# Optimization experiments

Measured on AMD Instinct MI355X. Metric: run time of the kernel, lower is better.

## Reference

```python
"""Hybrid bidirectional encoder trunk: DEPTH interleaved pre-RMSNorm residual layers.
Layer i uses token mixer (i mod 3) alone:
  A = dense bidirectional grouped-query attention with per-head RMS-normalised q/k and
      2-D axial rotary positions (row = t // GRID_W, column = t % GRID_W), swept in 128-query blocks;
  B = LongNet-style mixture of centred dilated sliding windows (head groups with (window, dilation)
      = (128,1), (512,4), (2048,16)), keys gathered by stride, ALiBi distance penalty, group outputs
      weighted by their softmax denominators;
  C = +-128 windowed grouped-query attention with ALiBi and a learned per-head sink logit, banded blocks.
Every layer is followed by a squared-ReLU MLP (hidden 4*D_MODEL). One final RMSNorm.
Input x: (BATCH, SEQ, D_MODEL) float32. Output: (BATCH, SEQ, D_MODEL).
"""
import jax
import jax.numpy as jnp
from jax import lax

D_MODEL = 1024
BATCH = 8
SEQ = 4096
DEPTH = 4

N_MIXERS = 3
HEAD_DIM = 64
BLOCK_Q = 128
GRID_W = 64
RMS_EPS = 1e-6
D_FF = 4 * D_MODEL
A_HEADS = D_MODEL // HEAD_DIM
A_KV_HEADS = A_HEADS // 4
ROPE_THETA = 10000.0
B_GROUPS = ((128, 1), (512, 4), (2048, 16))
B_HEADS_PER_GROUP = 6
B_KV_PER_GROUP = 2
C_HEADS = D_MODEL // HEAD_DIM
C_KV_HEADS = C_HEADS // 4
C_WINDOW = 128


def rmsnorm(x, gain):
    xf = x.astype(jnp.float32)
    y = xf * lax.rsqrt(jnp.mean(xf * xf, axis=-1, keepdims=True) + RMS_EPS)
    return (y * gain.astype(jnp.float32)).astype(x.dtype)


def alibi_slopes(n_heads):
    return 2.0 ** (-8.0 * jnp.arange(1, n_heads + 1, dtype=jnp.float32) / n_heads)


def stack_blocks(y, batch, seq):
    y = jnp.moveaxis(y, 0, 1)
    return y.reshape((batch, seq) + y.shape[3:])


def axial_rope_angles(seq):
    rows = seq // GRID_W
    row = jnp.repeat(jnp.arange(rows, dtype=jnp.float32), GRID_W)
    col = jnp.tile(jnp.arange(GRID_W, dtype=jnp.float32), rows)
    axis_dim = HEAD_DIM // 2
    inv_freq = ROPE_THETA ** (-jnp.arange(0, axis_dim, 2, dtype=jnp.float32) / axis_dim)
    return row[:, None] * inv_freq, col[:, None] * inv_freq


def rotate(x, ang):
    shape = (ang.shape[0],) + (1,) * (x.ndim - 3) + (ang.shape[1],)
    cos = jnp.cos(ang).reshape(shape).astype(x.dtype)
    sin = jnp.sin(ang).reshape(shape).astype(x.dtype)
    x1, x2 = jnp.split(x, 2, axis=-1)
    return jnp.concatenate([x1 * cos - x2 * sin, x2 * cos + x1 * sin], axis=-1)


def axial_rope(x, ang_row, ang_col):
    half = HEAD_DIM // 2
    return jnp.concatenate([rotate(x[..., :half], ang_row), rotate(x[..., half:], ang_col)], axis=-1)


def mixer_a(h, w_qkv, q_gain, k_gain, w_o):
    b, s, _ = h.shape
    rep = A_HEADS // A_KV_HEADS
    qkv = h @ w_qkv
    q, k, v = jnp.split(qkv, [A_HEADS * HEAD_DIM, (A_HEADS + A_KV_HEADS) * HEAD_DIM], axis=-1)
    q = rmsnorm(q.reshape(b, s, A_KV_HEADS, rep, HEAD_DIM), q_gain)
    k = rmsnorm(k.reshape(b, s, A_KV_HEADS, HEAD_DIM), k_gain)
    v = v.reshape(b, s, A_KV_HEADS, HEAD_DIM)
    ang_row, ang_col = axial_rope_angles(s)
    q = axial_rope(q, ang_row, ang_col) * (HEAD_DIM ** -0.5)
    k = axial_rope(k, ang_row, ang_col)

    def block(i):
        qb = lax.dynamic_slice_in_dim(q, i * BLOCK_Q, BLOCK_Q, axis=1)
        sc = jnp.einsum('bqhgd,bkhd->bhgqk', qb, k).astype(jnp.float32)
        p = jax.nn.softmax(sc, axis=-1).astype(v.dtype)
        o = jnp.einsum('bhgqk,bkhd->bqhgd', p, v)
        return o.reshape(b, BLOCK_Q, A_HEADS * HEAD_DIM)

    o = stack_blocks(lax.map(block, jnp.arange(s // BLOCK_Q)), b, s)
    return o @ w_o


def mixer_b(h, w_qkv, w_o):
    b, s, _ = h.shape
    n_g = len(B_GROUPS)
    rep = B_HEADS_PER_GROUP // B_KV_PER_GROUP
    nq = n_g * B_HEADS_PER_GROUP * HEAD_DIM
    nk = n_g * B_KV_PER_GROUP * HEAD_DIM
    qkv = h @ w_qkv
    q, k, v = jnp.split(qkv, [nq, nq + nk], axis=-1)
    q = q.reshape(b, s, n_g, B_KV_PER_GROUP, rep, HEAD_DIM) * (HEAD_DIM ** -0.5)
    k = k.reshape(b, s, n_g, B_KV_PER_GROUP, HEAD_DIM)
    v = v.reshape(b, s, n_g, B_KV_PER_GROUP, HEAD_DIM)
    slopes = alibi_slopes(n_g * B_HEADS_PER_GROUP).reshape(n_g, B_KV_PER_GROUP, rep)
    outs, lses = [], []
    for g, (window, dil) in enumerate(B_GROUPS):
        n_side = (window // 2) // dil
        offs = jnp.arange(-n_side, n_side + 1) * dil
        bias = -slopes[g][:, :, None, None] * jnp.abs(offs).astype(jnp.float32)
        qg, kg, vg = q[:, :, g], k[:, :, g], v[:, :, g]

        def block(i, qg=qg, kg=kg, vg=vg, offs=offs, bias=bias):
            start = i * BLOCK_Q
            idx = start + jnp.arange(BLOCK_Q)[:, None] + offs[None, :]
            valid = (idx >= 0) & (idx < s)
            idx = jnp.clip(idx, 0, s - 1)
            kb = jnp.take(kg, idx, axis=1)
            vb = jnp.take(vg, idx, axis=1)
            qb = lax.dynamic_slice_in_dim(qg, start, BLOCK_Q, axis=1)
            sc = jnp.einsum('bqhgd,bqnhd->bhgqn', qb, kb).astype(jnp.float32) + bias
            sc = jnp.where(valid, sc, -jnp.inf)
            m = jnp.max(sc, axis=-1, keepdims=True)
            p = jnp.exp(sc - m)
            den = jnp.sum(p, axis=-1, keepdims=True)
            o = jnp.einsum('bhgqn,bqnhd->bqhgd', (p / den).astype(vb.dtype), vb)
            lse = (m + jnp.log(den))[..., 0].transpose(0, 3, 1, 2)
            return o, lse

        o_g, lse_g = lax.map(block, jnp.arange(s // BLOCK_Q))
        outs.append(stack_blocks(o_g, b, s))
        lses.append(stack_blocks(lse_g, b, s))
    alpha = jax.nn.softmax(jnp.stack(lses, axis=2), axis=2)
    o = jnp.stack(outs, axis=2) * alpha[..., None].astype(h.dtype)
    return o.reshape(b, s, nq) @ w_o


def mixer_c(h, w_qkv, sinks, w_o):
    b, s, _ = h.shape
    rep = C_HEADS // C_KV_HEADS
    span = BLOCK_Q + 2 * C_WINDOW
    qkv = h @ w_qkv
    q, k, v = jnp.split(qkv, [C_HEADS * HEAD_DIM, (C_HEADS + C_KV_HEADS) * HEAD_DIM], axis=-1)
    q = q.reshape(b, s, C_KV_HEADS, rep, HEAD_DIM) * (HEAD_DIM ** -0.5)
    pad = ((0, 0), (C_WINDOW, C_WINDOW), (0, 0), (0, 0))
    kp = jnp.pad(k.reshape(b, s, C_KV_HEADS, HEAD_DIM), pad)
    vp = jnp.pad(v.reshape(b, s, C_KV_HEADS, HEAD_DIM), pad)
    slopes = alibi_slopes(C_HEADS).reshape(C_KV_HEADS, rep)[:, :, None, None]
    sink = sinks.astype(jnp.float32).reshape(1, C_KV_HEADS, rep, 1, 1)

    def block(i):
        start = i * BLOCK_Q
        qb = lax.dynamic_slice_in_dim(q, start, BLOCK_Q, axis=1)
        kb = lax.dynamic_slice_in_dim(kp, start, span, axis=1)
        vb = lax.dynamic_slice_in_dim(vp, start, span, axis=1)
        tq = start + jnp.arange(BLOCK_Q)
        tk = start - C_WINDOW + jnp.arange(span)
        dist = jnp.abs(tk[None, :] - tq[:, None])
        valid = (dist <= C_WINDOW) & (tk[None, :] >= 0) & (tk[None, :] < s)
        sc = jnp.einsum('bqhgd,bkhd->bhgqk', qb, kb).astype(jnp.float32)
        sc = jnp.where(valid, sc - slopes * dist.astype(jnp.float32), -jnp.inf)
        logits = jnp.concatenate([sc, jnp.broadcast_to(sink, sc.shape[:-1] + (1,))], axis=-1)
        p = jax.nn.softmax(logits, axis=-1)[..., :-1].astype(vb.dtype)
        o = jnp.einsum('bhgqk,bkhd->bqhgd', p, vb)
        return o.reshape(b, BLOCK_Q, C_HEADS * HEAD_DIM)

    o = stack_blocks(lax.map(block, jnp.arange(s // BLOCK_Q)), b, s)
    return o @ w_o


def squared_relu_mlp(h, w1, w2):
    u = jax.nn.relu(h @ w1)
    return (u * u) @ w2


def setup_inputs(seed: int = 0) -> dict:
    key = jax.random.key(seed)
    ks = iter(jax.random.split(key, 32))
    kinds = [i % N_MIXERS for i in range(DEPTH)]
    n_a, n_b, n_c = kinds.count(0), kinds.count(1), kinds.count(2)

    def dense(k, shape):
        return jax.random.normal(k, shape, jnp.float32) * (shape[-2] ** -0.5)

    def gain(k, shape):
        return 1.0 + 0.05 * jax.random.normal(k, shape, jnp.float32)

    a_cols = (A_HEADS + 2 * A_KV_HEADS) * HEAD_DIM
    b_q = len(B_GROUPS) * B_HEADS_PER_GROUP * HEAD_DIM
    b_cols = b_q + 2 * len(B_GROUPS) * B_KV_PER_GROUP * HEAD_DIM
    c_cols = (C_HEADS + 2 * C_KV_HEADS) * HEAD_DIM
    return {
        "x": jax.random.normal(next(ks), (BATCH, SEQ, D_MODEL), jnp.float32),
        "attn_norm": gain(next(ks), (DEPTH, D_MODEL)),
        "mlp_norm": gain(next(ks), (DEPTH, D_MODEL)),
        "a_w_qkv": dense(next(ks), (n_a, D_MODEL, a_cols)),
        "a_q_gain": gain(next(ks), (n_a, HEAD_DIM)),
        "a_k_gain": gain(next(ks), (n_a, HEAD_DIM)),
        "a_w_o": dense(next(ks), (n_a, A_HEADS * HEAD_DIM, D_MODEL)),
        "b_w_qkv": dense(next(ks), (n_b, D_MODEL, b_cols)),
        "b_w_o": dense(next(ks), (n_b, b_q, D_MODEL)),
        "c_w_qkv": dense(next(ks), (n_c, D_MODEL, c_cols)),
        "c_sinks": 0.5 * jax.random.normal(next(ks), (n_c, C_HEADS), jnp.float32),
        "c_w_o": dense(next(ks), (n_c, C_HEADS * HEAD_DIM, D_MODEL)),
        "mlp_w1": dense(next(ks), (DEPTH, D_MODEL, D_FF)),
        "mlp_w2": dense(next(ks), (DEPTH, D_FF, D_MODEL)),
        "final_norm": gain(next(ks), (D_MODEL,)),
    }


def reference(x, attn_norm, mlp_norm, a_w_qkv, a_q_gain, a_k_gain, a_w_o, b_w_qkv, b_w_o,
              c_w_qkv, c_sinks, c_w_o, mlp_w1, mlp_w2, final_norm):
    h = x
    used = [0, 0, 0]
    for layer in range(DEPTH):
        kind = layer % N_MIXERS
        j = used[kind]
        used[kind] += 1
        hn = rmsnorm(h, attn_norm[layer])
        if kind == 0:
            mix = mixer_a(hn, a_w_qkv[j], a_q_gain[j], a_k_gain[j], a_w_o[j])
        elif kind == 1:
            mix = mixer_b(hn, b_w_qkv[j], b_w_o[j])
        else:
            mix = mixer_c(hn, c_w_qkv[j], c_sinks[j], c_w_o[j])
        h = h + mix
        h = h + squared_relu_mlp(rmsnorm(h, mlp_norm[layer]), mlp_w1[layer], mlp_w2[layer])
    return rmsnorm(h, final_norm)
```

## Files before the change

### kernel.hip

```cpp
#include <hip/hip_runtime.h>
#include <hip/hip_cooperative_groups.h>
#include <cstdio>
#include <cstdint>
namespace cg = cooperative_groups;

namespace pg8 {
#define PG8_LAS __attribute__((address_space(3)))
typedef unsigned short bf16_t;
typedef short bf16x8 __attribute__((ext_vector_type(8)));
typedef float f32x4 __attribute__((ext_vector_type(4)));
typedef unsigned u32x4 __attribute__((ext_vector_type(4)));
constexpr int BM = 256, BK = 64, HALF = 128, HTB = HALF * BK * 2  , STAGE_BYTES = 8 * HTB, NXCD = 8, WGM = 8;

__host__ __device__ __forceinline__ int lds_byte(int r, int c) { const int st = (r >> 4) * 2 + (c >> 5), rr = r & 15, cc = c & 31, ob = rr * 64 + cc * 2; return st * 1024 + (ob ^ (((ob >> 9) & 1) << 5)); }
__host__ __device__ __forceinline__ void stage_rc(int b, int& R, int& C) { const int st = b / 1024, sb = b % 1024, swz = sb ^ (((sb >> 9) & 1) << 5); R = (st >> 1) * 16 + swz / 64; C = (st & 1) * 32 + (swz % 64) / 2; }
__host__ __device__ __forceinline__ int perm32(int rho) { const int n = rho >> 4, i = rho & 15; return 8 * (i >> 2) + 4 * n + (i & 3); }

struct Unit { int pm, pn; };
struct Gemm { const bf16_t* A; const bf16_t* Bt; int M, N, K; };

struct StaticOrder {
    int nM, nN, nwg, G, c;
    __host__ __device__ void init(int M, int N, int G_, int c_) { nM = M / BM; nN = N / BM; nwg = nM * nN; G = G_; c = c_; }
    __host__ __device__ bool next(int i, Unit& u) const {
// ... 38 lines not shown

template <int KIND> struct EpiQKV {
    static constexpr bool PERM = true, AFTER_DRAIN = false;
    unsigned char* ws; PG8_LAS unsigned char* lds; int ja; mutable int cnt;
    __device__ __forceinline__ void operator()(const f32x4 (&acc)[2][2][4][2], const Unit& u, int wr, int wc, int fr, int fq) const {
        asm volatile("" : "+v"(fr), "+v"(fq));
        asm volatile("" : "+s"(wr), "+s"(wc));
        constexpr int NQH = (KIND == 1) ? 18 : 16, NKH = (KIND == 1) ? 6 : 4;
        const int hcol = 4 * u.pn + wc;
        int type, hh;
        if (hcol < NQH) { type = 0; hh = hcol; } else if (hcol < NQH + NKH) { type = 1; hh = hcol - NQH; } else if (hcol < NQH + 2 * NKH) { type = 2; hh = hcol - NQH - NKH; } else { ++cnt; return; }
        const PG8_LAS float* ss = (const PG8_LAS float*)(lds + LDS_RSTD) + 256 * cnt;
        ++cnt;
        const PG8_LAS f32x4* rope = (const PG8_LAS f32x4*)(lds + LDS_ROPE);
        float gn[2][8];
        if (KIND == 0) {
            const PG8_LAS float* gsrc = (const PG8_LAS float*)(lds + LDS_GAIN) + ja * 128 + ((type == 0) ? 0 : 64);
            if (type < 2) {
#pragma unroll
                for (int bj = 0; bj < 2; ++bj)
#pragma unroll
                    for (int n = 0; n < 2; ++n)
#pragma unroll
                        for (int j = 0; j < 4; ++j) gn[bj][n * 4 + j] = gsrc[32 * bj + 16 * n + 4 * fq + j];
            }
        }
        int hin = hh, g = 0;
        if (KIND == 1) { if (type == 0) { g = hh / 6; hin = hh - 6 * g; } else { g = hh >> 1; hin = hh & 1; } }
        if (KIND == 1 && g == 1) body<2>(acc, u, wr, wc, fr, fq, type, hin, g, ss, rope, gn);
        else if (KIND == 1 && g == 2) body<4>(acc, u, wr, wc, fr, fq, type, hin, g, ss, rope, gn);
        else body<0>(acc, u, wr, wc, fr, fq, type, hin, g, ss, rope, gn);
    }
    template <int gsh> __device__ __forceinline__ void body(const f32x4 (&acc)[2][2][4][2], const Unit& u, int wr, int wc, int fr, int fq, int type, int hin, int g, const PG8_LAS float* ss, const PG8_LAS f32x4* rope, const float (&gn)[2][8]) const {
#pragma unroll
        for (int ai = 0; ai < 2; ++ai)
#pragma unroll
            for (int m = 0; m < 4; ++m) {
                int frl = fr; asm volatile("" : "+v"(frl));
                const int row = u.pm * BM + ai * HALF + wr * 64 + m * 16 + frl;
                const int b = row >> 12, t = row & (SEQ - 1);
                const float rstd = ss[ai * HALF + wr * 64 + m * 16 + frl];
                float v[2][8];
#pragma unroll
                for (int bj = 0; bj < 2; ++bj)
#pragma unroll
                    for (int n = 0; n < 2; ++n)
#pragma unroll
                        for (int j = 0; j < 4; ++j) v[bj][n * 4 + j] = acc[ai][bj][m][n][j] * rstd;
                if (KIND == 0 && type < 2) {
                    float s2 = 0.f;
#pragma unroll
                    for (int bj = 0; bj < 2; ++bj)
#pragma unroll
                        for (int e = 0; e < 8; ++e) s2 += v[bj][e] * v[bj][e];
                    s2 += __shfl_xor(s2, 16); s2 += __shfl_xor(s2, 32);
                    const float r = __builtin_amdgcn_rsqf(s2 * (1.0f / 64.0f) + RMS_EPS);
#pragma unroll
                    for (int bj = 0; bj < 2; ++bj)
#pragma unroll
                        for (int e = 0; e < 8; ++e) v[bj][e] *= r * gn[bj][e];
#pragma unroll
                    for (int bj = 0; bj < 2; ++bj) {
                        const int pos = (bj == 0) ? (t >> 6) : (t & 63);
                        const f32x4 cs0 = rope[(pos * 16 + 4 * fq) >> 1], cs1 = rope[((pos * 16 + 4 * fq) >> 1) + 1];
                        const float cc[4] = {cs0[0], cs0[2], cs1[0], cs1[2]}, sn[4] = {cs0[1], cs0[3], cs1[1], cs1[3]};
#pragma unroll
                        for (int j = 0; j < 4; ++j) {
                            const float x1 = v[bj][j], x2 = v[bj][4 + j];
                            v[bj][j] = x1 * cc[j] - x2 * sn[j]; v[bj][4 + j] = x2 * cc[j] + x1 * sn[j];
                        }
                    }
                }
                if (type == 0) {
#pragma unroll
                    for (int bj = 0; bj < 2; ++bj)
#pragma unroll
                        for (int e = 0; e < 8; ++e) v[bj][e] *= QSCALE;
                }
                const int dmask = (1 << gsh) - 1;
                const int vb = (b << gsh) + (t & dmask), idx = t >> gsh, lsh = 12 - gsh;
                if (type < 2) {
                    const int nh = (type == 0) ? ((KIND == 1) ? 6 : 16) : ((KIND == 1) ? 2 : 4);
                    unsigned char* base = ws + ((type == 0) ? WS_Q : WS_K) + ((KIND == 1) ? (size_t)g * ((size_t)NBATCH * nh * SEQ * 128) : 0);
                    const unsigned off = ((unsigned)(((vb * nh + hin) << lsh) + idx) * 64u + 8u * fq) * 2u;
#pragma unroll
                    for (int bj = 0; bj < 2; ++bj) {
                        u32x4 w; w.x = cvt_pk_bf16(v[bj][0], v[bj][1]); w.y = cvt_pk_bf16(v[bj][2], v[bj][3]); w.z = cvt_pk_bf16(v[bj][4], v[bj][5]); w.w = cvt_pk_bf16(v[bj][6], v[bj][7]);
                        *(u32x4*)(base + off + 64 * bj) = w;
                    }
                } else {
                    const int nh = (KIND == 1) ? 2 : 4;
                    unsigned char* base = ws + WS_VT + ((KIND == 1) ? (size_t)g * ((size_t)NBATCH * nh * SEQ * 128) : 0);
                    unsigned off = ((unsigned)((((vb * nh + hin) * 64 + 8 * fq) << lsh) + perm_key(idx))) * 2u;
                    const unsigned dstep = 2u << lsh;
#pragma unroll
                    for (int bj = 0; bj < 2; ++bj) {
#pragma unroll
                        for (int e = 0; e < 8; ++e) {
                            const unsigned pk = cvt_pk_bf16(v[bj][e], 0.f);
                            *(bf16_t*)(base + off) = (bf16_t)(pk & 0xffffu);
                            off += dstep;
                        }
                        off += 24u * dstep;
                    }
                }
                __builtin_amdgcn_sched_barrier(0);
            }
    }
};

struct EpiRes {
    static constexpr bool PERM = true, AFTER_DRAIN = false;
    bf16_t* hb; float* ssout;
    __device__ __forceinline__ void operator()(const f32x4 (&acc)[2][2][4][2], const Unit& u, int wr, int wc, int fr, int fq) const {
        asm volatile("" : "+v"(fr), "+v"(fq));
        const unsigned o0 = (unsigned)((u.pm * BM + wr * 64 + fr) * DM + u.pn * BM + wc * 32 + 8 * fq);
        u32x4 hv[2][2];
#pragma unroll
        for (int bj = 0; bj < 2; ++bj) hv[0][bj] = *(const u32x4*)((const char*)hb + (o0 + bj * HALF) * 2u);
#pragma unroll
        for (int it = 0; it < 8; ++it) {
            const int ai = it >> 2, m = it & 3, cur = it & 1, nxt = cur ^ 1;
            if (it + 1 < 8) {
                const int ai2 = (it + 1) >> 2, m2 = (it + 1) & 3;
                const unsigned o2 = o0 + (unsigned)((ai2 * HALF + m2 * 16) * DM);
#pragma unroll
                for (int bj = 0; bj < 2; ++bj) hv[nxt][bj] = *(const u32x4*)((const char*)hb + (o2 + bj * HALF) * 2u);
            }
            const unsigned o1 = o0 + (unsigned)((ai * HALF + m * 16) * DM);
            float q = 0.f;
#pragma unroll
            for (int bj = 0; bj < 2; ++bj) {
                const unsigned o = o1 + bj * HALF;
                const u32x4 hw = hv[cur][bj];
                f32x4 v0, v1;
                v0[0] = __builtin_bit_cast(float, hw.x << 16); v0[1] = __builtin_bit_cast(float, hw.x & 0xffff0000u); v0[2] = __builtin_bit_cast(float, hw.y << 16); v0[3] = __builtin_bit_cast(float, hw.y & 0xffff0000u);
                v1[0] = __builtin_bit_cast(float, hw.z << 16); v1[1] = __builtin_bit_cast(float, hw.z & 0xffff0000u); v1[2] = __builtin_bit_cast(float, hw.w << 16); v1[3] = __builtin_bit_cast(float, hw.w & 0xffff0000u);
                v0 = v0 + acc[ai][bj][m][0]; v1 = v1 + acc[ai][bj][m][1];
                u32x4 w; w.x = cvt_pk_bf16(v0[0], v0[1]); w.y = cvt_pk_bf16(v0[2], v0[3]); w.z = cvt_pk_bf16(v1[0], v1[1]); w.w = cvt_pk_bf16(v1[2], v1[3]);
                *(u32x4*)((char*)hb + o * 2u) = w;
                q += (v0[0] * v0[0] + v0[1] * v0[1]) + (v0[2] * v0[2] + v0[3] * v0[3]) + (v1[0] * v1[0] + v1[1] * v1[1]) + (v1[2] * v1[2] + v1[3] * v1[3]);
            }
            q += __shfl_xor(q, 16); q += __shfl_xor(q, 32);
            const int row = u.pm * BM + ai * HALF + wr * 64 + m * 16 + fr;
            if (fq == 0) ssout[(size_t)row * 16 + u.pn * 4 + wc] = q;
        }
    }
};

struct EpiMlp1 {
    static constexpr bool PERM = true, AFTER_DRAIN = false;
    PG8_LAS unsigned char* lds; bf16_t* U; mutable int cnt;
    __device__ __forceinline__ void operator()(const f32x4 (&acc)[2][2][4][2], const Unit& u, int wr, int wc, int fr, int fq) const {
        const PG8_LAS float* ss = (const PG8_LAS float*)(lds + LDS_RSTD) + 256 * cnt;
        ++cnt;
#pragma unroll
        for (int ai = 0; ai < 2; ++ai)
#pragma unroll
            for (int m = 0; m < 4; ++m) {
                const int row = u.pm * BM + ai * HALF + wr * 64 + m * 16 + fr;
                const float rstd = ss[ai * HALF + wr * 64 + m * 16 + fr];
#pragma unroll
                for (int bj = 0; bj < 2; ++bj) {
                    f32x4 v0 = acc[ai][bj][m][0] * rstd, v1 = acc[ai][bj][m][1] * rstd;
#pragma unroll
                    for (int j = 0; j < 4; ++j) { const float a = fmaxf(v0[j], 0.f), c = fmaxf(v1[j], 0.f); v0[j] = a * a; v1[j] = c * c; }
                    u32x4 w; w.x = cvt_pk_bf16(v0[0], v0[1]); w.y = cvt_pk_bf16(v0[2], v0[3]); w.z = cvt_pk_bf16(v1[0], v1[1]); w.w = cvt_pk_bf16(v1[2], v1[3]);
                    *(u32x4*)((char*)U + (unsigned)(row * DFF + u.pn * BM + bj * HALF + wc * 32 + 8 * fq) * 2u) = w;
                }
            }
    }
};
template <class Epi, class Sched, bool ALIGN_EPI = false, bool SP2 = false>
__device__ __forceinline__ void gemm_phase(PG8_LAS unsigned char* lds, const Gemm g, const Sched& S, const Epi& E) {
    int tid_ = threadIdx.x; asm volatile("" : "+v"(tid_));
    const int tid = tid_, wid = __builtin_amdgcn_readfirstlane(tid >> 6), lane = tid & 63, wr = wid >> 2, wc = wid & 3, fr = lane & 15, fq = lane >> 4;
    const int K = g.K, nt = K / BK;
    unsigned voffA[2], voffB[2];
#pragma unroll
    for (int i = 0; i < 2; ++i) { int R, C; stage_rc(tid * 16 + i * 8192, R, C); const int Rb = Epi::PERM ? ((R & ~31) + perm32(R & 31)) : R;
        voffA[i] = (unsigned)(R * K + C) * 2u; voffB[i] = (unsigned)(Rb * K + C) * 2u; }
    const size_t kstep = (size_t)(BK * 2);
    const size_t hstep = (size_t)HALF * K * 2;
    const size_t tstep = 2 * hstep;
    const unsigned ldsw = (unsigned)wid * 1024u;
    const int aoff = lds_byte(wr * 64 + fr, fq * 8), boff = lds_byte(wc * 32 + fr, fq * 8);
// ... 352 lines not shown
        const int qw = qb * 512 + 64 * wave;
        bf16x8 qf[NQ][4];
#pragma unroll
        for (int j = 0; j < NQ; ++j) {
            const bf16_t* qp = Qg + ((size_t)(vb * 16 + hq) * SEQ + qw + 32 * j + r32) * 64 + 8 * hi;
#pragma unroll
            for (int s = 0; s < 4; ++s) qf[j][s] = *(const bf16x8*)(qp + 16 * s);
        }
        const char* kbu = (const char*)(Kg + (size_t)(vb * 4 + kvh) * SEQ * 64);
        const char* vbu = (const char*)(Vg + (size_t)(vb * 4 + kvh) * 64 * SEQ);
        const unsigned kof = (unsigned)tid * 16u, vof = (unsigned)(srow * SEQ + schunk * 8) * 2u;
        float lsum[NQ]; f32x16 oacc[NQ][2]; bf16x8 pfp[NQ][2][2];
#pragma unroll
        for (int j = 0; j < NQ; ++j) {
            lsum[j] = 0.f;
#pragma unroll
            for (int i = 0; i < 16; ++i) { oacc[j][0][i] = 0.f; oacc[j][1][i] = 0.f; }
#pragma unroll
            for (int kb = 0; kb < 2; ++kb)
#pragma unroll
                for (int hh = 0; hh < 2; ++hh) pfp[j][kb][hh] = (bf16x8){0, 0, 0, 0, 0, 0, 0, 0};
        }
        u32x4 kreg = *(const u32x4*)(kbu + kof), vreg = *(const u32x4*)(vbu + vof);
        *(LAS u32x4*)(lds + sdst) = kreg; *(LAS u32x4*)(lds + VRING + sdst) = vreg;
        __syncthreads();
        int vprev = VRING + 2 * AT_TILEB, vcur = VRING, vnext = VRING + AT_TILEB;
        f32x16 sB[NQ];
#pragma unroll
        for (int j = 0; j < NQ; ++j)
#pragma unroll
            for (int i = 0; i < 16; ++i) sB[j][i] = NEG_BIG;
#pragma unroll 1
        for (int kt = 0; kt < NT; ++kt) {
            const int tn = (kt + 1 < NT) ? kt + 1 : kt;
            kreg = *(const u32x4*)(kbu + (size_t)tn * 8192 + kof);
            vreg = *(const u32x4*)(vbu + (size_t)tn * 128 + vof);
            const LAS unsigned char* kl = lds + (kt & 1) * AT_TILEB;
            const LAS unsigned char* vl = lds + vprev;
#define AF_QK(dst, kb) do { _Pragma("unroll") for (int j = 0; j < NQ; ++j) _Pragma("unroll") for (int i = 0; i < 16; ++i) dst[j][i] = 0.f; \
            _Pragma("unroll") for (int s = 0; s < 4; ++s) { const bf16x8 kf = *(const LAS bf16x8*)(kl + (32 * (kb) + r32) * AT_ROWB + (2 * s + hi) * 16); \
                _Pragma("unroll") for (int j = 0; j < NQ; ++j) dst[j] = __builtin_amdgcn_mfma_f32_32x32x16_bf16(kf, qf[j][s], dst[j], 0, 0, 0); } } while (0)
#define AF_PV(kb) do { _Pragma("unroll") for (int hh = 0; hh < 2; ++hh) _Pragma("unroll") for (int db = 0; db < 2; ++db) { \
            const bf16x8 vf = *(const LAS bf16x8*)(vl + (32 * db + r32) * AT_ROWB + (2 * (2 * (kb) + hh) + hi) * 16); \
            _Pragma("unroll") for (int j = 0; j < NQ; ++j) oacc[j][db] = __builtin_amdgcn_mfma_f32_32x32x16_bf16(vf, pfp[j][kb][hh], oacc[j][db], 0, 0, 0); } } while (0)
#define AF_EXP(src, kb) do { _Pragma("unroll") for (int j = 0; j < NQ; ++j) { float ps = 0.f; \
            _Pragma("unroll") for (int i = 0; i < 16; ++i) { const float pv = __builtin_amdgcn_exp2f(src[j][i]); src[j][i] = pv; ps += pv; } \
            lsum[j] += ps; \
            _Pragma("unroll") for (int hh = 0; hh < 2; ++hh) { u32x4 w; w.x = cvtpk_s(src[j][8 * hh + 0], src[j][8 * hh + 1]); w.y = cvtpk_s(src[j][8 * hh + 2], src[j][8 * hh + 3]); \
                w.z = cvtpk_s(src[j][8 * hh + 4], src[j][8 * hh + 5]); w.w = cvtpk_s(src[j][8 * hh + 6], src[j][8 * hh + 7]); pfp[j][kb][hh] = __builtin_bit_cast(bf16x8, w); } } } while (0)
#define AF_SCHED() do { _Pragma("unroll") for (int q_ = 0; q_ < 16; ++q_) { __builtin_amdgcn_sched_group_barrier(0x008, 1, 0); __builtin_amdgcn_sched_group_barrier(0x400, 2, 0); \
            __builtin_amdgcn_sched_group_barrier(0x002, 3, 0); __builtin_amdgcn_sched_group_barrier(0x100, 1, 0); } } while (0)
            f32x16 sA[NQ];
            AF_QK(sA, 0); AF_PV(0); AF_EXP(sB, 1);
            AF_SCHED();
            AF_QK(sB, 1); AF_PV(1); AF_EXP(sA, 0);
            AF_SCHED();
            *(LAS u32x4*)(lds + ((kt + 1) & 1) * AT_TILEB + sdst) = kreg; *(LAS u32x4*)(lds + vnext + sdst) = vreg;
            { const int tmp = vprev; vprev = vcur; vcur = vnext; vnext = tmp; }
            __syncthreads();
        }
        {
            const LAS unsigned char* vl = lds + vprev;
            AF_EXP(sB, 1);
            AF_PV(0); AF_PV(1);
        }
        __syncthreads();
#pragma unroll
        for (int j = 0; j < NQ; ++j) {
            const float ltot = lsum[j] + __shfl_xor(lsum[j], 32);
            const float inv = 1.0f / ltot;
            const int row = vb * SEQ + qw + 32 * j + r32;
            bf16_t* op = Og + (size_t)row * 1024 + hq * 64 + 4 * hi;
#pragma unroll
            for (int db = 0; db < 2; ++db)
#pragma unroll
                for (int q4 = 0; q4 < 4; ++q4) {
                    u32x2 w; w.x = cvtpk_s(oacc[j][db][4 * q4 + 0] * inv, oacc[j][db][4 * q4 + 1] * inv); w.y = cvtpk_s(oacc[j][db][4 * q4 + 2] * inv, oacc[j][db][4 * q4 + 3] * inv);
                    *(u32x2*)(op + 32 * db + 8 * q4) = w;
                }
        }
    }
}

__device__ __forceinline__ void mixb_fix(bf16_t* Og, const float* LSE, int gw, int NGW, int lane) {
    asm volatile("" : "+v"(lane));
    for (int m = gw; m < MTOK; m += NGW) {
        const float* ls = LSE + (size_t)m * 18;
#pragma unroll
        for (int c3 = 0; c3 < 3; ++c3) {
            const int c = lane + 64 * c3;
            if (c < 144) {
                const int head = c >> 3, g = head / 6, kr = head - 6 * g;
                const float l0 = ls[kr], l1 = ls[6 + kr], l2 = ls[12 + kr];
                const float mx = fmaxf(l0, fmaxf(l1, l2));
                const float e0 = exp2f(l0 - mx), e1 = exp2f(l1 - mx), e2 = exp2f(l2 - mx);
                const float a = ((g == 0) ? e0 : (g == 1) ? e1 : e2) / (e0 + e1 + e2);
                u32x4* pp = (u32x4*)(Og + (size_t)m * 1152) + c;
                u32x4 w = *pp;
                unsigned ww[4] = {w.x, w.y, w.z, w.w};
#pragma unroll
                for (int k = 0; k < 4; ++k) { const float f0 = __builtin_bit_cast(float, ww[k] << 16) * a, f1 = __builtin_bit_cast(float, ww[k] & 0xffff0000u) * a; ww[k] = cvt_pk_bf16(f0, f1); }
                w.x = ww[0]; w.y = ww[1]; w.z = ww[2]; w.w = ww[3];
                *pp = w;
            }
        }
    }
}

#define XB_TMO      128
#define XB_XCNT(j)  (256  + 64 * (j))
#define XB_XSUB(j)  (1280 + 64 * (j))
#define XB_XGEN(j)  (2304 + 64 * (j))
#define XB_TOP      3328
#define XB_TOPGEN   3392
#define XCD_BAR_WORDS 3456
#define XB_SPIN_CAP (1u << 18)

__device__ __forceinline__ unsigned xb_ld(unsigned* p)              { return __hip_atomic_load(p, __ATOMIC_RELAXED, __HIP_MEMORY_SCOPE_AGENT); }
__device__ __forceinline__ unsigned xb_add(unsigned* p, unsigned v) { return __hip_atomic_fetch_add(p, v, __ATOMIC_RELAXED, __HIP_MEMORY_SCOPE_AGENT); }
__device__ __forceinline__ unsigned xb_xcc_id() { return (unsigned)__builtin_amdgcn_s_getreg((3 << 11) | 20) & 0xFu; }
#define XB_SPIN(cond, bar) do { unsigned _sp = 0; while (cond) { __builtin_amdgcn_s_sleep(1); \
    if ((++_sp & 255u) == 0u) { if (xb_ld(&(bar)[XB_TMO])) break; if (_sp > XB_SPIN_CAP) { atomicAdd(&(bar)[XB_TMO], 1u); break; } } } } while (0)

struct XcdBarrier {
    unsigned* bar; unsigned x;
    volatile LAS unsigned* st;
};

__device__ __forceinline__ XcdBarrier xcd_barrier_post(unsigned* bar, volatile LAS unsigned* st) {
    XcdBarrier b; b.bar = bar; b.x = xb_xcc_id(); b.st = st;
    if (threadIdx.x == 0) (void)xb_add(&bar[XB_XCNT(b.x)], 1u);
    return b;
}
__device__ __forceinline__ void xcd_barrier_complete(unsigned* bar, unsigned x, unsigned& nloc, unsigned& nx) {
    const unsigned G = gridDim.x * gridDim.y * gridDim.z;
    unsigned sum, cnt, mine, sp = 0u;
    for (;;) {
        sum = 0u; cnt = 0u; mine = 0u;
#pragma unroll
        for (unsigned j = 0; j < 16; ++j) { const unsigned c = xb_ld(&bar[XB_XCNT(j)]); sum += c; cnt += (c > 0u) ? 1u : 0u; mine = (j == x) ? c : mine; }
        if (sum == G) break;
        __builtin_amdgcn_s_sleep(1);
        if ((++sp & 255u) == 0u) { if (xb_ld(&bar[XB_TMO])) break; if (sp > XB_SPIN_CAP) { atomicAdd(&bar[XB_TMO], 1u); break; } }
    }
    nloc = mine > 0u ? mine : 1u; nx = cnt > 0u ? cnt : 1u;
}

__device__ __forceinline__ void xcd_barrier(const XcdBarrier& b) {
    asm volatile("s_waitcnt vmcnt(0)" ::: "memory");
    __syncthreads();
    if (threadIdx.x == 0) {
        unsigned* bar = b.bar;
        __builtin_amdgcn_s_waitcnt(0);
        unsigned nloc = b.st[0], nx = b.st[1];
        if (nloc == 0u) { xcd_barrier_complete(bar, b.x, nloc, nx); b.st[0] = nloc; b.st[1] = nx; }
        const unsigned old = xb_add(&bar[XB_XSUB(b.x)], 1u);
        const unsigned gen = old / nloc;
        if (old + 1u == (gen + 1u) * nloc) {
            __builtin_amdgcn_fence(__ATOMIC_RELEASE, "agent");
            asm volatile("s_waitcnt vmcnt(0)" ::: "memory");
            const unsigned og = xb_add(&bar[XB_TOP], 1u);
            const unsigned tg = og / nx;
            if (og + 1u == (tg + 1u) * nx) xb_add(&bar[XB_TOPGEN], 1u);
            else XB_SPIN(xb_ld(&bar[XB_TOPGEN]) == tg, bar);
            __builtin_amdgcn_fence(__ATOMIC_ACQUIRE, "agent");
            xb_add(&bar[XB_XGEN(b.x)], 1u);
// ... 19 lines not shown

__global__ void __launch_bounds__(512, 2) fwd_kernel(Params p) {
    extern __shared__ __attribute__((aligned(16))) unsigned char lds_raw[];
    LAS unsigned char* lds = (LAS unsigned char*)lds_raw;
    cg::grid_group grid = cg::this_grid();
    volatile LAS unsigned* xst = (volatile LAS unsigned*)(lds + LDS_BYTES - 64);
    if (threadIdx.x < 2) xst[threadIdx.x] = 0u;
    __syncthreads();
    XcdBarrier xbar = xcd_barrier_post((unsigned*)(p.ws + WS_BAR), xst);
    {
        LAS float* rope = (LAS float*)(lds + LDS_ROPE); LAS float* gl = (LAS float*)(lds + LDS_GAIN);
        for (int i = threadIdx.x; i < 1024; i += 512) { const int pos = i >> 4, f = i & 15; const float ang = (float)pos * exp2f(-(float)f * 0.83048202372184059f); rope[2 * i] = cosf(ang); rope[2 * i + 1] = sinf(ang); }
        if (threadIdx.x < 256) { const int i = threadIdx.x, ja = i >> 7, qk = (i >> 6) & 1, d = i & 63; gl[i] = (qk == 0 ? p.in[4] : p.in[5])[ja * 64 + d]; }
    }
#define GRID_SYNC() do { asm volatile("s_waitcnt vmcnt(0) lgkmcnt(0)" ::: "memory"); grid.sync(); asm volatile("buffer_inv sc1\n\ts_waitcnt vmcnt(0)" ::: "memory"); GRID_SYNC2(); } while (0)
#define XBAR_SYNC() do { xcd_barrier(xbar); asm volatile("buffer_inv sc1\n\ts_waitcnt vmcnt(0)" ::: "memory"); } while (0)
#ifdef PROBE_DUP_SYNC
#define GRID_SYNC2() do { grid.sync(); asm volatile("buffer_inv sc1\n\ts_waitcnt vmcnt(0)" ::: "memory"); } while (0)
#else
#define GRID_SYNC2() do { } while (0)
#endif
    const int wave = __builtin_amdgcn_readfirstlane((int)threadIdx.x >> 6);
#define LANE() ({ int l_ = (int)threadIdx.x & 63; asm volatile("" : "+v"(l_)); l_; })
    const int G = gridDim.x, gw = blockIdx.x * 8 + wave, NGW = G * 8;
    unsigned char* ws = p.ws;
#define GAS __attribute__((address_space(1)))
#define WSP() ({ GAS unsigned char* q_ = (GAS unsigned char*)ws; asm volatile("" : "+s"(q_)); (unsigned char*)q_; })
#define SSP(i) ((float*)(WSP() + WS_SSP) + (size_t)(i) * MTOK * 16)
#define LSE_ ((float*)(WSP() + WS_LSE))
#define WB_ ((bf16_t*)(WSP() + WS_W))
#define HB_ ((bf16_t*)(WSP() + WS_HB))
#define U_ ((bf16_t*)(WSP() + WS_U))
#define Qb_ ((bf16_t*)(WSP() + WS_Q))
#define Kb_ ((bf16_t*)(WSP() + WS_K))
#define Vb_ ((bf16_t*)(WSP() + WS_VT))
#define Ob_ ((bf16_t*)(WSP() + WS_O))
    float* h = p.out;

#ifndef PHMASK
#define PHMASK 0xffff
#endif
    if (PHMASK & 1) prologue(p, lds, gw, NGW, wave, LANE());
#ifdef PROBE_DUP_PRO
    __syncthreads(); prologue(p, lds, gw, NGW, wave, LANE());
#endif
    GRID_SYNC();

#pragma unroll 1
    for (int layer = 0; layer < 4; ++layer) {
        const int kind = (layer == 3) ? 0 : layer;
        const int ja = (layer == 3) ? 1 : 0;
        const size_t weq = (layer == 0) ? WE_QKV0 : (layer == 1) ? WE_QKV1 : (layer == 2) ? WE_QKV2 : WE_QKV3;
        const size_t weo = (layer == 0) ? WE_WO0 : (layer == 1) ? WE_WO1 : (layer == 2) ? WE_WO2 : WE_WO3;
        if (kind == 0 && (PHMASK & 2)) {
            pg8::Gemm g{HB_, WB_ + weq, MTOK, 1536, DM}; pg8::StaticOrder S; S.init(MTOK, 1536, G, (int)blockIdx.x);
            fill_rstd(lds, S, SSP(2 * layer));
            pg8::EpiQKV<0> E{WSP(), lds, ja, 0};
            pg8::gemm_phase<pg8::EpiQKV<0>, pg8::StaticOrder, true, true>(lds, g, S, E);
        } else if (kind == 1 && (PHMASK & 4)) {
            pg8::Gemm g{HB_, WB_ + weq, MTOK, 2048, DM}; pg8::StaticOrder S; S.init(MTOK, 2048, G, (int)blockIdx.x);
            fill_rstd(lds, S, SSP(2 * layer));
            pg8::EpiQKV<1> E{WSP(), lds, 0, 0};
            pg8::gemm_phase<pg8::EpiQKV<1>, pg8::StaticOrder, true, true>(lds, g, S, E);
        } else if (kind == 2 && (PHMASK & 8)) {
            pg8::Gemm g{HB_, WB_ + weq, MTOK, 1536, DM}; pg8::StaticOrder S; S.init(MTOK, 1536, G, (int)blockIdx.x);
            fill_rstd(lds, S, SSP(2 * layer));
            pg8::EpiQKV<2> E{WSP(), lds, 0, 0};
            pg8::gemm_phase<pg8::EpiQKV<2>, pg8::StaticOrder, true, true>(lds, g, S, E);
        }
        XBAR_SYNC();
        if (kind == 0) {
            const LAS float* gl = (const LAS float*)(lds + LDS_GAIN) + ja * 128;
            int lane3 = threadIdx.x & 63; asm volatile("" : "+v"(lane3));
            float gq = fabsf(gl[lane3]), gk = fabsf(gl[64 + lane3]);
#pragma unroll
            for (int o = 1; o < 64; o <<= 1) { gq = fmaxf(gq, __shfl_xor(gq, o)); gk = fmaxf(gk, __shfl_xor(gk, o)); }
            const bool fastp = __builtin_amdgcn_readfirstlane((QSCALE * 64.0f * gq * gk <= 60.0f) ? 1 : 0) != 0;
            if (fastp) { if (PHMASK & 16) attn_dense_fast(lds, Qb_, Kb_, Vb_, Ob_); }
            else if (PHMASK & 16) attn_phase<0>(lds, Qb_, Kb_, Vb_, Ob_, LSE_, nullptr);
#ifdef PROBE_DUP_A
            __syncthreads(); attn_phase<0>(lds, Qb_, Kb_, Vb_, Ob_, LSE_, nullptr);
#endif
        }
        else if (kind == 1) { if (PHMASK & 32) attn_phase<1>(lds, Qb_, Kb_, Vb_, Ob_, LSE_, nullptr);
#ifdef PROBE_DUP_BC
            __syncthreads(); attn_phase<1>(lds, Qb_, Kb_, Vb_, Ob_, LSE_, nullptr);
#endif
            XBAR_SYNC(); mixb_fix(Ob_, LSE_, gw, NGW, LANE()); }
        else { if (PHMASK & 64) attn_phase<2>(lds, Qb_, Kb_, Vb_, Ob_, LSE_, p.in[10]);
#ifdef PROBE_DUP_BC
            __syncthreads(); attn_phase<2>(lds, Qb_, Kb_, Vb_, Ob_, LSE_, p.in[10]);
#endif
        }
        XBAR_SYNC();
        if (PHMASK & 128) {
            const int Ko = (kind == 1) ? 1152 : 1024;
            pg8::Gemm g{Ob_, WB_ + weo, MTOK, DM, Ko}; pg8::StaticOrder S; S.init(MTOK, DM, G, (int)blockIdx.x);
            pg8::EpiRes E{HB_, SSP(2 * layer + 1)};
            pg8::gemm_phase<pg8::EpiRes, pg8::StaticOrder, true, true>(lds, g, S, E);
        }
        XBAR_SYNC();
        if (PHMASK & 256) {
            pg8::Gemm g{HB_, WB_ + WE_W1 + (size_t)layer * 4096 * 1024, MTOK, DFF, DM}; pg8::StaticOrder S; S.init(MTOK, DFF, G, (int)blockIdx.x);
            fill_rstd(lds, S, SSP(2 * layer + 1));
            pg8::EpiMlp1 E{lds, U_, 0};
            pg8::gemm_phase<pg8::EpiMlp1, pg8::StaticOrder, true, true>(lds, g, S, E);
#ifdef PROBE_DUP_MLP1
            __syncthreads(); pg8::gemm_phase<pg8::EpiMlp1, pg8::StaticOrder, true, true>(lds, g, S, E);
#endif
        }
        XBAR_SYNC();
        if (PHMASK & 512) {
            pg8::Gemm g{U_, WB_ + WE_W2 + (size_t)layer * 4096 * 1024, MTOK, DM, DFF}; pg8::StaticOrder S; S.init(MTOK, DM, G, (int)blockIdx.x);
            pg8::EpiRes E{HB_, SSP(2 * layer + 2)};
            pg8::gemm_phase<pg8::EpiRes, pg8::StaticOrder, true, true>(lds, g, S, E);
        }
        XBAR_SYNC();
    }
    {
        const float* fg = p.in[14]; const float* ss8 = SSP(8); const bf16_t* hbf = HB_;
        const int lane2 = LANE();
        f32x4 gg[4];
#pragma unroll
        for (int j = 0; j < 4; ++j) gg[j] = ((const f32x4*)fg)[4 * lane2 + j];
        for (int m = gw; m < MTOK; m += NGW) {
            const float rstd = __builtin_amdgcn_rsqf(row_ss(ss8, m) * (1.0f / DM) + RMS_EPS);
            const u32x4* hr = (const u32x4*)(hbf + (size_t)m * DM) + 2 * lane2;
            const u32x4 w0 = hr[0], w1 = hr[1];
            const unsigned ww[8] = {w0.x, w0.y, w0.z, w0.w, w1.x, w1.y, w1.z, w1.w};
            f32x4* orow = (f32x4*)(h + (size_t)m * DM) + 4 * lane2;
#pragma unroll
            for (int j = 0; j < 4; ++j) {
                f32x4 v;
                v[0] = __builtin_bit_cast(float, ww[2 * j] << 16); v[1] = __builtin_bit_cast(float, ww[2 * j] & 0xffff0000u);
                v[2] = __builtin_bit_cast(float, ww[2 * j + 1] << 16); v[3] = __builtin_bit_cast(float, ww[2 * j + 1] & 0xffff0000u);
                orow[j] = v * rstd * gg[j];
            }
        }
    }
}

extern "C" void kernel_launch(void* const* d_in, const int* in_sizes, int n_in, void* d_out, int out_size, void* d_ws, size_t ws_size, hipStream_t stream) {
    static int grid = 0;
    if (grid == 0) {
        if (n_in != 15 || out_size != MTOK * DM || ws_size < WS_END) { fprintf(stderr, "kernel_launch: unexpected shapes (n_in %d out %d ws %zu)\n", n_in, out_size, ws_size); grid = -1; return; }
        int dev = 0, cus = 0, per_cu = 0;
        hipGetDevice(&dev);
        hipDeviceGetAttribute(&cus, hipDeviceAttributeMultiprocessorCount, dev);
        if (hipFuncSetAttribute((const void*)fwd_kernel, hipFuncAttributeMaxDynamicSharedMemorySize, LDS_BYTES) != hipSuccess) { fprintf(stderr, "kernel_launch: hipFuncSetAttribute failed\n"); grid = -1; return; }
        if (hipOccupancyMaxActiveBlocksPerMultiprocessor(&per_cu, (const void*)fwd_kernel, 512, LDS_BYTES) != hipSuccess || per_cu < 1) { fprintf(stderr, "kernel_launch: occupancy query gave %d\n", per_cu); per_cu = 1; }
        (void)hipGetLastError();
        grid = cus * per_cu;
    }
    if (grid < 0) return;
    if (hipMemsetAsync((char*)d_ws + WS_BAR, 0, 16384, stream) != hipSuccess) { fprintf(stderr, "kernel_launch: hipMemsetAsync failed\n"); return; }
    Params p{};
    for (int i = 0; i < 15; ++i) p.in[i] = (const float*)d_in[i];
    p.out = (float*)d_out; p.ws = (unsigned char*)d_ws;
    void* args[] = {&p};
    hipError_t e = hipLaunchCooperativeKernel((const void*)fwd_kernel, dim3(grid), dim3(512), args, LDS_BYTES, stream);
    if (e != hipSuccess) fprintf(stderr, "cooperative launch failed: %s (grid %d)\n", hipGetErrorString(e), grid);
}
```

Before: 4.857 ms.

## Add per-wave banded attention for mixers B and C with MFMA-fragment K/V layout

Replaces the LDS-staged attention phase for the dilated-window mixer and the windowed-sink mixer with a per-wave banded kernel. Each wave handles 32 queries and loads K and V fragments straight from global memory, prefetching the next key tile into registers. The QKV epilogue now writes K and transposed V for these mixers in a tiled layout that matches the MFMA fragments, so each lane can do contiguous 16-byte loads. This removes LDS staging and workgroup barriers but depends on the global cache for K/V reuse and adds register pressure. The probe paths still call the old attention phase, which now reads the new layout.

```diff
diff --git a/kernel.hip b/kernel.hip
--- a/kernel.hip
+++ b/kernel.hip
@@ -144,17 +144,25 @@
                 if (type < 2) {
                     const int nh = (type == 0) ? ((KIND == 1) ? 6 : 16) : ((KIND == 1) ? 2 : 4);
                     unsigned char* base = ws + ((type == 0) ? WS_Q : WS_K) + ((KIND == 1) ? (size_t)g * ((size_t)NBATCH * nh * SEQ * 128) : 0);
-                    const unsigned off = ((unsigned)(((vb * nh + hin) << lsh) + idx) * 64u + 8u * fq) * 2u;
+                    unsigned off = ((unsigned)(((vb * nh + hin) << lsh) + idx) * 64u + 8u * fq) * 2u; unsigned bjstep = 64u;
+                    if (KIND != 0 && type == 1) {
+                        off = (unsigned)((vb * nh + hin) << lsh) * 128u + ((unsigned)(idx >> 5) * 4u + (fq >> 1)) * 1024u + ((fq & 1) * 32u + (idx & 31)) * 16u; bjstep = 2048u;
+                    }
 #pragma unroll
                     for (int bj = 0; bj < 2; ++bj) {
                         u32x4 w; w.x = cvt_pk_bf16(v[bj][0], v[bj][1]); w.y = cvt_pk_bf16(v[bj][2], v[bj][3]); w.z = cvt_pk_bf16(v[bj][4], v[bj][5]); w.w = cvt_pk_bf16(v[bj][6], v[bj][7]);
-                        *(u32x4*)(base + off + 64 * bj) = w;
+                        *(u32x4*)(base + off + bjstep * bj) = w;
                     }
                 } else {
                     const int nh = (KIND == 1) ? 2 : 4;
                     unsigned char* base = ws + WS_VT + ((KIND == 1) ? (size_t)g * ((size_t)NBATCH * nh * SEQ * 128) : 0);
                     unsigned off = ((unsigned)((((vb * nh + hin) * 64 + 8 * fq) << lsh) + perm_key(idx))) * 2u;
-                    const unsigned dstep = 2u << lsh;
+                    unsigned dstep = 2u << lsh, bjskip = 24u * dstep;
+                    if (KIND != 0) {
+                        const unsigned pk_ = (unsigned)perm_key(idx), ks = pk_ & 63u, c8 = ks >> 3;
+                        off = (unsigned)(((vb * nh + hin) * 64) << lsh) * 2u + (((pk_ >> 6) * 2u) * 4u + (c8 >> 1)) * 1024u + (c8 & 1u) * 512u + (8u * fq) * 16u + (ks & 7u) * 2u;
+                        dstep = 16u; bjskip = 4096u - 8u * 16u;
+                    }
 #pragma unroll
                     for (int bj = 0; bj < 2; ++bj) {
 #pragma unroll
@@ -163,7 +171,7 @@
                             *(bf16_t*)(base + off) = (bf16_t)(pk & 0xffffu);
                             off += dstep;
                         }
-                        off += 24u * dstep;
+                        off += bjskip;
                     }
                 }
                 __builtin_amdgcn_sched_barrier(0);
@@ -682,6 +690,118 @@
     }
 }
 
+template <int MODE> __device__ __forceinline__ void attn_banded(const bf16_t* __restrict__ Qg, const bf16_t* __restrict__ Kg, const bf16_t* __restrict__ Vg, bf16_t* Og, float* LSE, const float* __restrict__ sinks, int gw, int NGW) {
+    int lane = threadIdx.x & 63; asm volatile("" : "+v"(lane));
+    const int r32 = lane & 31, hi = lane >> 5;
+    constexpr int HQ = (MODE == 1) ? 6 : 16, HKV = (MODE == 1) ? 2 : 4, WIN = (MODE == 1) ? 64 : 128, OPITCH = (MODE == 1) ? 1152 : 1024;
+    constexpr int NITEMS = (MODE == 1) ? 3 * 6144 : 16384;
+    for (int it = gw; it < NITEMS; it += NGW) {
+        int g = 0, vb, hq, qblk;
+        if (MODE == 1) { g = it / 6144; const int r = it - g * 6144; const int nqs = 7 - 2 * g;   qblk = r & ((1 << nqs) - 1); const int r2 = r >> nqs; hq = r2 % 6; vb = r2 / 6; }
+        else { qblk = it & 127; hq = (it >> 7) & 15; vb = it >> 11; }
+        const int gsh = 2 * g, lsh = 12 - gsh, L = 1 << lsh;
+        const int kvh = (MODE == 1) ? hq / 3 : hq >> 2;
+        const int qw = qblk * 32;
+        const size_t gq = (MODE == 1) ? (size_t)g * ((size_t)NBATCH * 6 * SEQ * 64) : 0, gk = (MODE == 1) ? (size_t)g * ((size_t)NBATCH * 2 * SEQ * 64) : 0;
+        bf16x8 qf[4];
+        { const bf16_t* qp = Qg + gq + ((((size_t)(vb * HQ + hq)) << lsh) + qw + r32) * 64 + 8 * hi;
+#pragma unroll
+          for (int s = 0; s < 4; ++s) qf[s] = *(const bf16x8*)(qp + 16 * s); }
+        const char* kp = (const char*)(Kg + gk + (((size_t)(vb * HKV + kvh)) << lsh) * 64) + lane * 16;
+        const char* vp = (const char*)(Vg + gk + ((((size_t)(vb * HKV + kvh)) * 64) << lsh)) + lane * 16;
+        int lo = (qw - WIN) >> 6; if (lo < 0) lo = 0;
+        int hiT = ((qw + 31 + WIN) >> 6) + 1; if (hiT > (L >> 6)) hiT = L >> 6;
+        float slope2;
+        if (MODE == 1) slope2 = exp2f(-8.0f * (float)(g * 6 + hq + 1) / 18.0f) * (float)(1 << gsh) * LOG2E;
+        else slope2 = exp2f(-8.0f * (float)(hq + 1) / 16.0f) * LOG2E;
+        float mrun = NEG_BIG, lrun = 0.f;
+        if (MODE == 2) { mrun = sinks[hq] * LOG2E; lrun = (hi == 0) ? 1.f : 0.f; }
+        f32x16 oacc[2];
+#pragma unroll
+        for (int i = 0; i < 16; ++i) { oacc[0][i] = 0.f; oacc[1][i] = 0.f; }
+        bf16x8 kf[2][4], vf[2][2][2];
+#define AB_LDK(t_) do { const char* b_ = kp + (size_t)(t_) * 8192; _Pragma("unroll") for (int kb = 0; kb < 2; ++kb) _Pragma("unroll") for (int s = 0; s < 4; ++s) kf[kb][s] = *(const bf16x8*)(b_ + kb * 4096 + s * 1024); } while (0)
+#define AB_LDV(t_) do { const char* b_ = vp + (size_t)(t_) * 8192; _Pragma("unroll") for (int db = 0; db < 2; ++db) _Pragma("unroll") for (int kb = 0; kb < 2; ++kb) _Pragma("unroll") for (int hh = 0; hh < 2; ++hh) \
+            vf[db][kb][hh] = *(const bf16x8*)(b_ + db * 4096 + (2 * kb + hh) * 1024); } while (0)
+        AB_LDK(lo); AB_LDV(lo);
+#pragma unroll 1
+        for (int kt = lo; kt < hiT; ++kt) {
+            const int tn = (kt + 1 < hiT) ? kt + 1 : kt;
+            f32x16 sacc[2];
+#pragma unroll
+            for (int kb = 0; kb < 2; ++kb) {
+#pragma unroll
+                for (int i = 0; i < 16; ++i) sacc[kb][i] = 0.f;
+#pragma unroll
+                for (int s = 0; s < 4; ++s) sacc[kb] = __builtin_amdgcn_mfma_f32_32x32x16_bf16(kf[kb][s], qf[s], sacc[kb], 0, 0, 0);
+            }
+            AB_LDK(tn);
+            {
+                const float fd0 = (float)(64 * kt + 4 * hi - (qw + r32));
+#pragma unroll
+                for (int kb = 0; kb < 2; ++kb)
+#pragma unroll
+                    for (int i = 0; i < 16; ++i) {
+                        const float dist = fabsf(fd0 + (float)(32 * kb + 8 * (i >> 2) + (i & 3)));
+                        sacc[kb][i] = (dist <= (float)WIN) ? (sacc[kb][i] - slope2 * dist) : NEG_BIG;
+                    }
+            }
+            float mx = sacc[0][0];
+#pragma unroll
+            for (int i = 1; i < 16; ++i) mx = fmaxf(mx, sacc[0][i]);
+#pragma unroll
+            for (int i = 0; i < 16; ++i) mx = fmaxf(mx, sacc[1][i]);
+            mx = fmaxf(mx, __shfl_xor(mx, 32));
+            if (__builtin_amdgcn_ballot_w64(mx > mrun) != 0ull) {
+                const float mnew = fmaxf(mrun, mx);
+                const float alpha = __builtin_amdgcn_exp2f(mrun - mnew);
+                mrun = mnew; lrun *= alpha;
+#pragma unroll
+                for (int i = 0; i < 16; ++i) { oacc[0][i] *= alpha; oacc[1][i] *= alpha; }
+            }
+            const float mcur = mrun;
+            float ps = 0.f;
+#pragma unroll
+            for (int kb = 0; kb < 2; ++kb)
+#pragma unroll
+                for (int i = 0; i < 16; ++i) { const float pv = __builtin_amdgcn_exp2f(sacc[kb][i] - mcur); sacc[kb][i] = pv; ps += pv; }
+            lrun += ps;
+            bf16x8 pf[2][2];
+#pragma unroll
+            for (int kb = 0; kb < 2; ++kb)
+#pragma unroll
+                for (int hh = 0; hh < 2; ++hh) {
+                    u32x4 w; w.x = cvtpk_s(sacc[kb][8 * hh + 0], sacc[kb][8 * hh + 1]); w.y = cvtpk_s(sacc[kb][8 * hh + 2], sacc[kb][8 * hh + 3]);
+                    w.z = cvtpk_s(sacc[kb][8 * hh + 4], sacc[kb][8 * hh + 5]); w.w = cvtpk_s(sacc[kb][8 * hh + 6], sacc[kb][8 * hh + 7]);
+                    pf[kb][hh] = __builtin_bit_cast(bf16x8, w);
+                }
+#pragma unroll
+            for (int db = 0; db < 2; ++db)
+#pragma unroll
+                for (int kb = 0; kb < 2; ++kb)
+#pragma unroll
+                    for (int hh = 0; hh < 2; ++hh) oacc[db] = __builtin_amdgcn_mfma_f32_32x32x16_bf16(vf[db][kb][hh], pf[kb][hh], oacc[db], 0, 0, 0);
+            AB_LDV(tn);
+        }
+#undef AB_LDK
+#undef AB_LDV
+        const float ltot = lrun + __shfl_xor(lrun, 32);
+        const float inv = 1.0f / ltot;
+        int row, hglob;
+        if (MODE == 1) { const int dmask = (1 << gsh) - 1; const int b = vb >> gsh, rr = vb & dmask; row = b * SEQ + rr + ((qw + r32) << gsh); hglob = g * 6 + hq; }
+        else { row = vb * SEQ + qw + r32; hglob = hq; }
+        bf16_t* op = Og + (size_t)row * OPITCH + hglob * 64 + 4 * hi;
+#pragma unroll
+        for (int db = 0; db < 2; ++db)
+#pragma unroll
+            for (int q4 = 0; q4 < 4; ++q4) {
+                u32x2 w; w.x = cvtpk_s(oacc[db][4 * q4 + 0] * inv, oacc[db][4 * q4 + 1] * inv); w.y = cvtpk_s(oacc[db][4 * q4 + 2] * inv, oacc[db][4 * q4 + 3] * inv);
+                *(u32x2*)(op + 32 * db + 8 * q4) = w;
+            }
+        if (MODE == 1) { if (hi == 0) LSE[(size_t)row * 18 + hglob] = mrun + __builtin_amdgcn_logf(ltot); }
+    }
+}
+
 __device__ __forceinline__ void mixb_fix(bf16_t* Og, const float* LSE, int gw, int NGW, int lane) {
     asm volatile("" : "+v"(lane));
     for (int m = gw; m < MTOK; m += NGW) {
@@ -867,12 +987,12 @@
             __syncthreads(); attn_phase<0>(lds, Qb_, Kb_, Vb_, Ob_, LSE_, nullptr);
 #endif
         }
-        else if (kind == 1) { if (PHMASK & 32) attn_phase<1>(lds, Qb_, Kb_, Vb_, Ob_, LSE_, nullptr);
+        else if (kind == 1) { if (PHMASK & 32) attn_banded<1>(Qb_, Kb_, Vb_, Ob_, LSE_, nullptr, gw, NGW);
 #ifdef PROBE_DUP_BC
             __syncthreads(); attn_phase<1>(lds, Qb_, Kb_, Vb_, Ob_, LSE_, nullptr);
 #endif
             XBAR_SYNC(); mixb_fix(Ob_, LSE_, gw, NGW, LANE()); }
-        else { if (PHMASK & 64) attn_phase<2>(lds, Qb_, Kb_, Vb_, Ob_, LSE_, p.in[10]);
+        else { if (PHMASK & 64) attn_banded<2>(Qb_, Kb_, Vb_, Ob_, LSE_, p.in[10], gw, NGW);
 #ifdef PROBE_DUP_BC
             __syncthreads(); attn_phase<2>(lds, Qb_, Kb_, Vb_, Ob_, LSE_, p.in[10]);
 #endif
```

Result: no change. 4.806 ms (-1.0%).
